# Kernel optimization log

Measured on AMD Instinct MI355X. Metric: run time of the kernel, lower is better.

## Reference

```python
"""Hybrid decoder trunk: 4 interleaved layers alternating (A) gated linear attention (GLA, chunked) and (B) sliding-window grouped-query attention with per-head attention sinks and ALiBi. Every layer also runs a 4-head cross-attention into 256 memory tokens, and every layer is followed by a squared-ReLU MLP.

Inputs:  x (BATCH, SEQ, D_MODEL) float32, mem (BATCH, 256, D_MODEL) float32, plus parameters.
Output:  (BATCH, SEQ, D_MODEL) float32 (after the final RMSNorm).
"""
import jax, jax.numpy as jnp
from jax import lax

D_MODEL = 2048
BATCH = 4
SEQ = 4096
DEPTH = 4

MEM_LEN = 256
N_MIXERS = 2
N_GLA_LAYERS = (DEPTH + 1) // 2
N_SWA_LAYERS = DEPTH // 2
RMS_EPS = 1e-5
NEG_INF = -1e30

X_HEADS = 4
X_HEAD_DIM = D_MODEL // 16
X_WIDTH = X_HEADS * X_HEAD_DIM

MIX_WIDTH = D_MODEL

GLA_HEADS = 4
GLA_DK = D_MODEL // 8
GLA_DV = (MIX_WIDTH - X_WIDTH) // GLA_HEADS
GLA_K = GLA_HEADS * GLA_DK
GLA_V = GLA_HEADS * GLA_DV
GLA_GATE_RANK = 16
GLA_TAU = 16.0
GLA_CHUNK = 64
GLA_IN = 2 * GLA_K + 2 * GLA_V + GLA_GATE_RANK + X_WIDTH

SWA_HEAD_DIM = 64
SWA_Q_HEADS = (MIX_WIDTH - X_WIDTH) // SWA_HEAD_DIM
SWA_GROUP = 8
SWA_KV_HEADS = SWA_Q_HEADS // SWA_GROUP
SWA_WINDOW = 128
SWA_BLOCK = SWA_WINDOW
SWA_IN = SWA_Q_HEADS * SWA_HEAD_DIM + 2 * SWA_KV_HEADS * SWA_HEAD_DIM + X_WIDTH

D_FF = 4 * D_MODEL


def rmsnorm(x, g):
    xf = x.astype(jnp.float32)
    y = xf * lax.rsqrt(jnp.mean(xf * xf, axis=-1, keepdims=True) + RMS_EPS)
    return (y * g.astype(jnp.float32)).astype(x.dtype)


def alibi_slopes(n):
    return jnp.exp2(-8.0 * jnp.arange(1, n + 1, dtype=jnp.float32) / n)


def gla_mixer(q, k, v, gate_lr, w_gate_up, b_gate):
    dt = v.dtype
    B, S = q.shape[0], q.shape[1]
    C = GLA_CHUNK
    n = S // C
    pre = (gate_lr @ w_gate_up + b_gate).astype(jnp.float32)
    log_a = jax.nn.log_sigmoid(pre) / GLA_TAU
    log_a = log_a.reshape(B, n, C, GLA_HEADS, GLA_DK)
    qc = q.astype(jnp.float32).reshape(B, n, C, GLA_HEADS, GLA_DK) * (GLA_DK ** -0.5)
    kc = k.astype(jnp.float32).reshape(B, n, C, GLA_HEADS, GLA_DK)
    vc = v.astype(jnp.float32).reshape(B, n, C, GLA_HEADS, GLA_DV)
    b = jnp.cumsum(log_a, axis=2)
    b_last = b[:, :, -1:]
    q_in = qc * jnp.exp(b)
    k_in = kc * jnp.exp(-b)
    k_out = kc * jnp.exp(b_last - b)
    causal = jnp.tril(jnp.ones((C, C), dtype=bool))
    A = jnp.einsum('bnihd,bnjhd->bnhij', q_in, k_in)
    A = jnp.where(causal, A, 0.0)
    o_intra = jnp.einsum('bnhij,bnjhv->bnihv', A, vc)

    def step(state, xs):
        q_n, k_n, v_n, decay_n = xs
        o_n = jnp.einsum('bihd,bhdv->bihv', q_n, state)
        state = decay_n[..., None] * state + jnp.einsum('bjhd,bjhv->bhdv', k_n, v_n)
        return state, o_n

    xs = (jnp.moveaxis(q_in, 1, 0), jnp.moveaxis(k_out, 1, 0), jnp.moveaxis(vc, 1, 0),
          jnp.moveaxis(jnp.exp(b_last[:, :, 0]), 1, 0))
    state0 = jnp.zeros((B, GLA_HEADS, GLA_DK, GLA_DV), jnp.float32)
    _, o_inter = lax.scan(step, state0, xs)
    o = o_intra + jnp.moveaxis(o_inter, 0, 1)
    return o.reshape(B, S, GLA_HEADS, GLA_DV).astype(dt)


def swa_sink_mixer(q, k, v, sinks):
    B, S = q.shape[0], q.shape[1]
    L = SWA_BLOCK
    n = S // L
    qb = q.reshape(B, n, L, SWA_KV_HEADS, SWA_GROUP, SWA_HEAD_DIM)
    pad = ((0, 0), (L, 0), (0, 0), (0, 0))
    kp = jnp.pad(k, pad).reshape(B, n + 1, L, SWA_KV_HEADS, SWA_HEAD_DIM)
    vp = jnp.pad(v, pad).reshape(B, n + 1, L, SWA_KV_HEADS, SWA_HEAD_DIM)
    kb = jnp.concatenate([kp[:, :-1], kp[:, 1:]], axis=2)
    vb = jnp.concatenate([vp[:, :-1], vp[:, 1:]], axis=2)
    s = jnp.einsum('bnqkgd,bnckd->bnkgqc', qb, kb).astype(jnp.float32) * (SWA_HEAD_DIM ** -0.5)
    qpos = jnp.arange(L)[:, None] + L
    kpos = jnp.arange(2 * L)[None, :]
    dist = (qpos - kpos)
    key_abs = (jnp.arange(n)[:, None] - 1) * L + jnp.arange(2 * L)[None, :]
    mask = ((dist >= 0) & (dist < SWA_WINDOW))[None] & (key_abs >= 0)[:, None, :]
    slopes = alibi_slopes(SWA_Q_HEADS).reshape(SWA_KV_HEADS, SWA_GROUP)
    s = s - slopes[:, :, None, None] * dist.astype(jnp.float32)
    s = jnp.where(mask[:, None, None], s, NEG_INF)
    sink = sinks.astype(jnp.float32).reshape(SWA_KV_HEADS, SWA_GROUP)[:, :, None, None]
    m = jnp.maximum(jnp.max(s, axis=-1, keepdims=True), sink)
    p = jnp.exp(s - m)
    probs = p / (jnp.sum(p, axis=-1, keepdims=True) + jnp.exp(sink - m))
    o = jnp.einsum('bnkgqc,bnckd->bnqkgd', probs.astype(v.dtype), vb)
    return o.reshape(B, S, SWA_Q_HEADS * SWA_HEAD_DIM)


def memory_attention(xq, mk, mv):
    s = jnp.einsum('bshd,bmhd->bhsm', xq, mk).astype(jnp.float32) * (X_HEAD_DIM ** -0.5)
    p = jax.nn.softmax(s, axis=-1)
    o = jnp.einsum('bhsm,bmhd->bshd', p.astype(mv.dtype), mv)
    return o.reshape(xq.shape[0], xq.shape[1], X_WIDTH)


def squared_relu_mlp(h, w_up, w_down):
    return jnp.square(jax.nn.relu(h @ w_up)) @ w_down


def setup_inputs(seed: int = 0) -> dict:
    key = jax.random.key(seed)
    ks = jax.random.split(key, 16)
    f32 = jnp.float32

    def w(k, shape, fan_in):
        return jax.random.normal(k, shape, f32) * (fan_in ** -0.5)

    def gain(k, shape):
        return 1.0 + 0.02 * jax.random.normal(k, shape, f32)

    return {
        'x': jax.random.normal(ks[0], (BATCH, SEQ, D_MODEL), f32),
        'mem': jax.random.normal(ks[1], (BATCH, MEM_LEN, D_MODEL), f32),
        'mem_norm_g': gain(ks[2], (D_MODEL,)),
        'attn_norm_g': gain(ks[3], (DEPTH, D_MODEL)),
        'w_in_gla': w(ks[4], (N_GLA_LAYERS, D_MODEL, GLA_IN), D_MODEL),
        'w_gate_up': w(ks[5], (N_GLA_LAYERS, GLA_GATE_RANK, GLA_K), GLA_GATE_RANK),
        'b_gate': 0.1 * jax.random.normal(ks[6], (N_GLA_LAYERS, GLA_K), f32),
        'gla_out_norm_g': gain(ks[7], (N_GLA_LAYERS, GLA_DV)),
        'w_in_swa': w(ks[8], (N_SWA_LAYERS, D_MODEL, SWA_IN), D_MODEL),
        'sinks': 0.5 * jax.random.normal(ks[9], (N_SWA_LAYERS, SWA_Q_HEADS), f32),
        'w_mem_kv': w(ks[10], (DEPTH, D_MODEL, 2 * X_WIDTH), D_MODEL),
        'w_out': w(ks[11], (DEPTH, MIX_WIDTH, D_MODEL), MIX_WIDTH),
        'mlp_norm_g': gain(ks[12], (DEPTH, D_MODEL)),
        'w_up': w(ks[13], (DEPTH, D_MODEL, D_FF), D_MODEL),
        'w_down': w(ks[14], (DEPTH, D_FF, D_MODEL), D_FF),
        'final_norm_g': gain(ks[15], (D_MODEL,)),
    }


def reference(x, mem, mem_norm_g, attn_norm_g, w_in_gla, w_gate_up, b_gate, gla_out_norm_g,
              w_in_swa, sinks, w_mem_kv, w_out, mlp_norm_g, w_up, w_down, final_norm_g):
    B, S = x.shape[0], x.shape[1]
    M = mem.shape[1]
    mem_n = rmsnorm(mem, mem_norm_g)
    gla_split = [GLA_K, 2 * GLA_K, 2 * GLA_K + GLA_V, 2 * GLA_K + 2 * GLA_V,
                 2 * GLA_K + 2 * GLA_V + GLA_GATE_RANK]
    q_w = SWA_Q_HEADS * SWA_HEAD_DIM
    kv_w = SWA_KV_HEADS * SWA_HEAD_DIM
    swa_split = [q_w, q_w + kv_w, q_w + 2 * kv_w]
    for i in range(DEPTH):
        h = rmsnorm(x, attn_norm_g[i])
        mkv = mem_n @ w_mem_kv[i]
        mk = mkv[..., :X_WIDTH].reshape(B, M, X_HEADS, X_HEAD_DIM)
        mv = mkv[..., X_WIDTH:].reshape(B, M, X_HEADS, X_HEAD_DIM)
        if i % N_MIXERS == 0:
            j = i // N_MIXERS
            proj = h @ w_in_gla[j]
            q, k, v, g_out, g_lr, xq = jnp.split(proj, gla_split, axis=-1)
            o = gla_mixer(q.reshape(B, S, GLA_HEADS, GLA_DK), k.reshape(B, S, GLA_HEADS, GLA_DK),
                          v.reshape(B, S, GLA_HEADS, GLA_DV), g_lr, w_gate_up[j], b_gate[j])
            o = rmsnorm(o, gla_out_norm_g[j]) * jax.nn.silu(g_out.reshape(B, S, GLA_HEADS, GLA_DV))
            o_mix = o.reshape(B, S, GLA_V)
        else:
            j = i // N_MIXERS
            proj = h @ w_in_swa[j]
            q, k, v, xq = jnp.split(proj, swa_split, axis=-1)
            o_mix = swa_sink_mixer(q.reshape(B, S, SWA_KV_HEADS, SWA_GROUP, SWA_HEAD_DIM),
                                   k.reshape(B, S, SWA_KV_HEADS, SWA_HEAD_DIM),
                                   v.reshape(B, S, SWA_KV_HEADS, SWA_HEAD_DIM), sinks[j])
        o_mem = memory_attention(xq.reshape(B, S, X_HEADS, X_HEAD_DIM), mk, mv)
        x = x + jnp.concatenate([o_mix, o_mem], axis=-1) @ w_out[i]
        x = x + squared_relu_mlp(rmsnorm(x, mlp_norm_g[i]), w_up[i], w_down[i])
    return rmsnorm(x, final_norm_g)
```

## Files before the change

### kernel.hip

```cpp
#include <hip/hip_runtime.h>
#include <hip/hip_cooperative_groups.h>
#include <cstdio>
#include <cstdint>
namespace cg = cooperative_groups;
#ifndef MK_MULTI
#define MK_MULTI 0
#endif
constexpr int NPHASES = 26;
#ifndef STG_BF
#define STG_BF 90u
#endif
#ifndef STG_RES
#define STG_RES 90u
#endif
namespace pg8 {
#define PG8_LAS __attribute__((address_space(3)))
typedef unsigned short bf16_t;
typedef short bf16x8 __attribute__((ext_vector_type(8)));
typedef float f32x4 __attribute__((ext_vector_type(4)));
typedef unsigned u32x4 __attribute__((ext_vector_type(4)));
constexpr int BM = 256, BK = 64, HALF = 128, HTB = HALF * BK * 2  , STAGE_BYTES = 8 * HTB, NXCD = 8, WGM = 8;

__host__ __device__ __forceinline__ int lds_byte(int r, int c) { const int st = (r >> 4) * 2 + (c >> 5), rr = r & 15, cc = c & 31, ob = rr * 64 + cc * 2; return st * 1024 + (ob ^ (((ob >> 9) & 1) << 5)); }
__host__ __device__ __forceinline__ void stage_rc(int b, int& R, int& C) { const int st = b / 1024, sb = b % 1024, swz = sb ^ (((sb >> 9) & 1) << 5); R = (st >> 1) * 16 + swz / 64; C = (st & 1) * 32 + (swz % 64) / 2; }
// ... 16 lines not shown
};

__device__ __forceinline__ unsigned cvt_pk_bf16(float lo, float hi) { unsigned r; asm volatile("v_cvt_pk_bf16_f32 %0, %1, %2" : "=v"(r) : "v"(lo), "v"(hi)); return r; }
typedef float f32x2 __attribute__((ext_vector_type(2)));
__device__ __forceinline__ float row_rstd(const float* part, int row, int fq) {
    const f32x4 a = *(const f32x4*)(part + (size_t)row * 32 + 8 * fq), b = *(const f32x4*)(part + (size_t)row * 32 + 8 * fq + 4);
    float s = ((a[0] + a[1]) + (a[2] + a[3])) + ((b[0] + b[1]) + (b[2] + b[3]));
    s += __shfl_xor(s, 16); s += __shfl_xor(s, 32);
    return 1.0f / sqrtf(s * (1.0f / 2048.0f) + 1e-5f); }
template <int ACT  > struct EpiBf16 {
    static constexpr bool PERM = true, AFTER_DRAIN = false;
    bf16_t* O; int ldc; const float* ssq;
    __device__ __forceinline__ void operator()(const f32x4 (&acc)[2][2][4][2], const Unit& u, int wr, int wc, int fr, int fq) const {
        const int row0 = u.pm * BM + wr * 64 + fr; const int col0 = u.pn * BM + wc * 32 + 8 * fq;
#pragma unroll
        for (int ai = 0; ai < 2; ++ai)
#pragma unroll
            for (int m = 0; m < 4; ++m) { const int row = row0 + ai * HALF + m * 16; bf16_t* rowp = O + (size_t)row * ldc + col0;
                const float rs = ssq ? row_rstd(ssq, row, fq) : 1.0f;
#pragma unroll
                for (int bj = 0; bj < 2; ++bj) { f32x4 v0 = acc[ai][bj][m][0] * rs, v1 = acc[ai][bj][m][1] * rs;
                    if (ACT == 2) { const f32x4 z = (f32x4){0.f, 0.f, 0.f, 0.f}; v0 = __builtin_elementwise_max(v0, z); v1 = __builtin_elementwise_max(v1, z); v0 = v0 * v0; v1 = v1 * v1; }
                    u32x4 w; w.x = cvt_pk_bf16(v0[0], v0[1]); w.y = cvt_pk_bf16(v0[2], v0[3]); w.z = cvt_pk_bf16(v1[0], v1[1]); w.w = cvt_pk_bf16(v1[2], v1[3]);
                    *(u32x4*)(rowp + bj * HALF) = w; } }
    }
};
struct EpiRes {
    static constexpr bool PERM = true, AFTER_DRAIN = false;
    bf16_t* x; int ldc; float* ssq;
    __device__ __forceinline__ void operator()(const f32x4 (&acc)[2][2][4][2], const Unit& u, int wr, int wc, int fr, int fq) const {
        const int col0 = u.pn * BM + wc * 32 + 8 * fq;
        u32x4 b2[2][4][2];
#pragma unroll
        for (int ai = 0; ai < 2; ++ai)
#pragma unroll
            for (int m = 0; m < 4; ++m)
#pragma unroll
                for (int bj = 0; bj < 2; ++bj) b2[ai][m][bj] = *(const u32x4*)(x + (size_t)(u.pm * BM + ai * HALF + wr * 64 + m * 16 + fr) * ldc + col0 + bj * HALF);
#pragma unroll
        for (int ai = 0; ai < 2; ++ai) {
#pragma unroll
            for (int m = 0; m < 4; ++m) { const int row = u.pm * BM + ai * HALF + wr * 64 + m * 16 + fr; const size_t off = (size_t)row * ldc + col0;
                float s = 0.f;
#pragma unroll
                for (int bj = 0; bj < 2; ++bj) { const u32x4 bb = b2[ai][m][bj];
                    f32x4 v0, v1; v0[0] = __uint_as_float(bb.x << 16); v0[1] = __uint_as_float(bb.x & 0xffff0000u); v0[2] = __uint_as_float(bb.y << 16); v0[3] = __uint_as_float(bb.y & 0xffff0000u);
                    v1[0] = __uint_as_float(bb.z << 16); v1[1] = __uint_as_float(bb.z & 0xffff0000u); v1[2] = __uint_as_float(bb.w << 16); v1[3] = __uint_as_float(bb.w & 0xffff0000u);
                    v0 = v0 + acc[ai][bj][m][0]; v1 = v1 + acc[ai][bj][m][1];
                    u32x4 w; w.x = cvt_pk_bf16(v0[0], v0[1]); w.y = cvt_pk_bf16(v0[2], v0[3]); w.z = cvt_pk_bf16(v1[0], v1[1]); w.w = cvt_pk_bf16(v1[2], v1[3]); *(u32x4*)(x + off + bj * HALF) = w;
                    s += (v0[0] * v0[0] + v0[1] * v0[1]) + (v0[2] * v0[2] + v0[3] * v0[3]) + (v1[0] * v1[0] + v1[1] * v1[1]) + (v1[2] * v1[2] + v1[3] * v1[3]); }
                s += __shfl_xor(s, 16); s += __shfl_xor(s, 32); if (fq == 0) ssq[(size_t)row * 32 + u.pn * 4 + wc] = s; }
            asm volatile("" ::: "memory"); }
    }
};
template <class Epi, class Sched, bool ALIGN_EPI = false, bool SP2 = false>
__device__ __forceinline__ void gemm_phase(PG8_LAS unsigned char* lds, const Gemm g, const Sched& S, const Epi& E) {
    int tid_ = threadIdx.x; asm volatile("" : "+v"(tid_));
    const int tid = tid_, wid = __builtin_amdgcn_readfirstlane(tid >> 6), lane = tid & 63, wr = wid >> 2, wc = wid & 3, fr = lane & 15, fq = lane >> 4;
    const int K = g.K, nt = K / BK;
    unsigned voffA[2], voffB[2];
#pragma unroll
    for (int i = 0; i < 2; ++i) { int R, C; stage_rc(tid * 16 + i * 8192, R, C); const int Rb = Epi::PERM ? ((R & ~31) + perm32(R & 31)) : R;
        voffA[i] = (unsigned)(R * K + C) * 2u; voffB[i] = (unsigned)(Rb * K + C) * 2u; }
    const size_t kstep = (size_t)(BK * 2);
    const size_t hstep = (size_t)HALF * K * 2;
    const size_t tstep = 2 * hstep;
    const unsigned ldsw = (unsigned)wid * 1024u;
    const int aoff = lds_byte(wr * 64 + fr, fq * 8), boff = lds_byte(wc * 32 + fr, fq * 8);
#define PG8_SA(b, h) (((b) * 2 + (h)) * HTB)
#define PG8_SB(b, h) ((4 + (b) * 2 + (h)) * HTB)
#define PG8_STAGE(bufoff, gbase, voff) do { _Pragma("unroll") for (int _i = 0; _i < 2; ++_i) \
        __builtin_amdgcn_global_load_lds((const unsigned*)((const char*)(gbase) + (voff)[_i]), (PG8_LAS unsigned*)(lds + (bufoff) + ldsw + _i * 8192), 16, 0, 0); } while (0)
#define PG8_LDA(dst, b, h) do { _Pragma("unroll") for (int m = 0; m < 4; ++m) _Pragma("unroll") for (int k = 0; k < 2; ++k) dst[m][k] = *(const PG8_LAS bf16x8*)(lds + PG8_SA(b, h) + aoff + m * 2048 + k * 1024); } while (0)
#define PG8_LDB(dst, b, h) do { _Pragma("unroll") for (int n = 0; n < 2; ++n) _Pragma("unroll") for (int k = 0; k < 2; ++k) dst[n][k] = *(const PG8_LAS bf16x8*)(lds + PG8_SB(b, h) + boff + n * 2048 + k * 1024); } while (0)
#define PG8_MMA(ai, bj, At, Bt) do { __builtin_amdgcn_s_setprio(1); _Pragma("unroll") for (int m = 0; m < 4; ++m) _Pragma("unroll") for (int n = 0; n < 2; ++n) _Pragma("unroll") for (int k = 0; k < 2; ++k) \
        acc[ai][bj][m][n] = __builtin_amdgcn_mfma_f32_16x16x32_bf16(Bt[n][k], At[m][k], acc[ai][bj][m][n], 0, 0, 0); __builtin_amdgcn_s_setprio(0); } while (0)
#define PG8_WAIT_V(n) asm volatile("s_waitcnt vmcnt(" #n ")" ::: "memory")
#define PG8_WAIT_L(n) asm volatile("s_waitcnt lgkmcnt(" #n ")" ::: "memory")
#define PG8_BAR __builtin_amdgcn_s_barrier()
#define PG8_SCHED __builtin_amdgcn_sched_barrier(0)
    Unit cur, nxt; int ui = 0;
    if (!S.next(0, cur)) return;
    f32x4 acc[2][2][4][2];
#pragma unroll
    for (int a = 0; a < 2; ++a)
#pragma unroll
        for (int b = 0; b < 2; ++b)
#pragma unroll
            for (int m = 0; m < 4; ++m)
#pragma unroll
                for (int n = 0; n < 2; ++n) acc[a][b][m][n] = (f32x4){0.f, 0.f, 0.f, 0.f};
    bf16x8 At[4][2], B0[2][2], B1[2][2];
    const char* cA = (const char*)g.A + (size_t)cur.pm * tstep; const char* cB = (const char*)g.Bt + (size_t)cur.pn * tstep;
    S.a_ready(cur);
    if constexpr (SP2) {
        PG8_STAGE(PG8_SB(0, 0), cB, voffB); PG8_STAGE(PG8_SB(0, 1), cB + hstep, voffB); PG8_STAGE(PG8_SA(0, 0), cA, voffA); PG8_STAGE(PG8_SA(0, 1), cA + hstep, voffA);
        if (wr == 1) PG8_BAR;
        PG8_WAIT_V(2); PG8_BAR;
        PG8_STAGE(PG8_SB(1, 0), cB + kstep, voffB); PG8_STAGE(PG8_SA(1, 0), cA + kstep, voffA); PG8_STAGE(PG8_SB(1, 1), cB + hstep + kstep, voffB);
        PG8_WAIT_V(6); PG8_BAR;
    } else {
        PG8_STAGE(PG8_SB(0, 0), cB, voffB); PG8_STAGE(PG8_SA(0, 0), cA, voffA); PG8_STAGE(PG8_SB(0, 1), cB + hstep, voffB); PG8_STAGE(PG8_SA(0, 1), cA + hstep, voffA);
        if (wr == 1) PG8_BAR;
        PG8_WAIT_V(4); PG8_BAR;
        PG8_STAGE(PG8_SB(1, 0), cB + kstep, voffB); PG8_STAGE(PG8_SA(1, 0), cA + kstep, voffA); PG8_STAGE(PG8_SB(1, 1), cB + hstep + kstep, voffB);
        PG8_WAIT_V(6); PG8_BAR;
// ... 45 lines not shown
#pragma unroll
                for (int m = 0; m < 4; ++m)
#pragma unroll
                    for (int n = 0; n < 2; ++n) acc[a][b][m][n] = (f32x4){0.f, 0.f, 0.f, 0.f};
        cur = nxt; cA = nA; cB = nB; ++ui;
        if constexpr (ALIGN_EPI) { if (wr == 1) PG8_BAR; }
    }
    PG8_WAIT_V(0);
    if constexpr (!ALIGN_EPI) { if (wr == 0) PG8_BAR; }
    PG8_BAR;
    if constexpr (Epi::AFTER_DRAIN) { E.fused(acc, cur, wr, wc, fr, fq, lds, wid, lane); S.done(cur); }
#undef PG8_SA
#undef PG8_SB
#undef PG8_STAGE
#undef PG8_LDA
#undef PG8_LDB
#undef PG8_MMA
#undef PG8_WAIT_V
#undef PG8_WAIT_L
#undef PG8_BAR
#undef PG8_SCHED
}
}

constexpr int NWAVES = 8, NTHR = 512;
constexpr int BATCH = 4, SEQ = 4096, D = 2048, MTOK = BATCH * SEQ, MEMLEN = 256, MROWS = BATCH * MEMLEN, FF = 8192;
constexpr int GLA_IN = 5648, GLA_NP = 5888, SWA_IN = 2432, SWA_NP = 2560;
constexpr int G_Q = 0, G_K = 1024, G_V = 2048, G_GO = 3584, G_LR = 5120, G_XQ = 5136;
constexpr int S_Q = 0, S_K = 1536, S_V = 1728, S_XQ = 1920;
constexpr float RMS_EPS = 1e-5f;
constexpr size_t MiB = 1u << 20;
constexpr size_t WS_CTL = 0, CTL_BYTES = 64 * 1024;
constexpr size_t WS_WGLA = 1 * MiB;
constexpr size_t WS_WSWA = WS_WGLA + 46 * MiB;
constexpr size_t WS_WMKV = WS_WSWA + 20 * MiB;
constexpr size_t WS_WOUT = WS_WMKV + 16 * MiB;
constexpr size_t WS_WUP  = WS_WOUT + 32 * MiB;
constexpr size_t WS_WDN  = WS_WUP + 128 * MiB;
constexpr size_t WS_XN   = WS_WDN + 128 * MiB;
constexpr size_t WS_PROJ = WS_XN + 64 * MiB;
constexpr size_t WS_CAT  = WS_PROJ + 184 * MiB;
constexpr size_t WS_MEMN = WS_CAT + 64 * MiB;
constexpr size_t WS_MKV  = WS_MEMN + 4 * MiB;
constexpr size_t WS_HB   = WS_MKV + 8 * MiB;
constexpr size_t WS_KOT  = WS_HB;
constexpr size_t WS_VT   = WS_KOT + 32 * MiB;
constexpr size_t WS_GA   = WS_VT + 48 * MiB;
constexpr size_t WS_DEC  = WS_GA + 8 * MiB;
constexpr size_t WS_ORAW = WS_DEC + 1 * MiB;
constexpr size_t WS_QIN  = WS_ORAW + 48 * MiB;
constexpr size_t WS_SSQ  = WS_HB + 256 * MiB;
constexpr size_t WS_END  = WS_SSQ + 4 * MiB;
static_assert(WS_QIN + 32 * MiB <= WS_HB + 256 * MiB, "GLA scratch fits under the MLP hidden buffer");
constexpr int LDS_BYTES = 147456;

#define LAS __attribute__((address_space(3)))
typedef unsigned short bf16;
typedef unsigned v4u __attribute__((ext_vector_type(4)));
typedef unsigned v2u __attribute__((ext_vector_type(2)));
typedef float f32x4 __attribute__((ext_vector_type(4)));
typedef float f32x16 __attribute__((ext_vector_type(16)));
typedef short bf16x8 __attribute__((ext_vector_type(8)));
typedef short s16x4 __attribute__((ext_vector_type(4)));
typedef LAS unsigned char* ldsp;

__device__ __forceinline__ unsigned pk2(float lo, float hi) {
    typedef float f2_t __attribute__((ext_vector_type(2))); typedef __bf16 b2_t __attribute__((ext_vector_type(2)));
    const f2_t v = {lo, hi}; const b2_t b = __builtin_convertvector(v, b2_t); return __builtin_bit_cast(unsigned, b); }
__device__ __forceinline__ float bf2f(unsigned short v) { return __uint_as_float((unsigned)v << 16); }
__device__ __forceinline__ float bflo(unsigned w) { return __uint_as_float(w << 16); }
__device__ __forceinline__ float bfhi(unsigned w) { return __uint_as_float(w & 0xffff0000u); }
__device__ __forceinline__ f32x16 mfma32(bf16x8 a, bf16x8 b, f32x16 c) { return __builtin_amdgcn_mfma_f32_32x32x16_bf16(a, b, c, 0, 0, 0); }
__device__ __forceinline__ f32x4 mfma16(bf16x8 a, bf16x8 b, f32x4 c) { return __builtin_amdgcn_mfma_f32_16x16x32_bf16(a, b, c, 0, 0, 0); }
__device__ __forceinline__ int crow(int reg, int h) { return (reg & 3) + 8 * (reg >> 2) + 4 * h; }
template <int S> __device__ __forceinline__ bf16x8 pack8(const f32x16& x) {
    v4u p; p.x = pk2(x[8 * S], x[8 * S + 1]); p.y = pk2(x[8 * S + 2], x[8 * S + 3]); p.z = pk2(x[8 * S + 4], x[8 * S + 5]); p.w = pk2(x[8 * S + 6], x[8 * S + 7]);
    return __builtin_bit_cast(bf16x8, p); }
__device__ __forceinline__ float wave_sum(float v) {
#pragma unroll
    for (int o = 1; o < 64; o <<= 1) v += __shfl_xor(v, o);
    return v; }

struct Args { const float* in[16]; float* out; unsigned char* ws; int ph_lo, ph_hi; };

struct Frame {
    ldsp lds; int tid, lane, wave, G, bid;
    const float* const* in;
    float* out; unsigned char* ws;
};

__device__ __forceinline__ void transpose_item(Frame& F, const float* W, int K, int N, bf16* WT, int kb, int nb, const float* gk = nullptr) {
    const int l = F.tid & 63, kg = F.tid >> 6, k0 = kb * 64, n0 = nb * 256;
    const bool inb = (n0 + 4 * l) < N;
    f32x4 v[2][4];
#pragma unroll
    for (int rep = 0; rep < 2; ++rep)
#pragma unroll
        for (int kk = 0; kk < 4; ++kk) v[rep][kk] = inb ? *(const f32x4*)(W + (size_t)(k0 + 4 * (kg + 8 * rep) + kk) * N + n0 + 4 * l) : (f32x4){0.f, 0.f, 0.f, 0.f};
    if (gk) {
#pragma unroll
        for (int rep = 0; rep < 2; ++rep) { const f32x4 gg = *(const f32x4*)(gk + k0 + 4 * (kg + 8 * rep)); v[rep][0] = v[rep][0] * gg.x; v[rep][1] = v[rep][1] * gg.y; v[rep][2] = v[rep][2] * gg.z; v[rep][3] = v[rep][3] * gg.w; } }
#pragma unroll
    for (int rep = 0; rep < 2; ++rep) { const int kq = kg + 8 * rep;
#pragma unroll
        for (int i = 0; i < 4; ++i) { const int n = 4 * l + i; v2u w; w.x = pk2(v[rep][0][i], v[rep][1][i]); w.y = pk2(v[rep][2][i], v[rep][3][i]);
            *(LAS v2u*)(F.lds + n * 128 + (((kq >> 1) ^ (l & 7)) * 16) + (kq & 1) * 8) = w; } }
    __syncthreads();
// ... 205 lines not shown
    __syncthreads();
    float cum[32]; float run = 0.f;
#pragma unroll
    for (int t = 0; t < 32; ++t) { const LAS f32x4* g4 = (const LAS f32x4*)(glr + (half * 32 + t) * 16); float pre = bg;
#pragma unroll
        for (int r4 = 0; r4 < 4; ++r4) { const f32x4 g = g4[r4]; pre += g.x * wg[4 * r4] + g.y * wg[4 * r4 + 1] + g.z * wg[4 * r4 + 2] + g.w * wg[4 * r4 + 3]; }
        run += log_sigmoid(pre) * 0.0625f; cum[t] = run; }
    tot[half * 256 + d] = run;
    __syncthreads();
    const float off = half ? tot[d] : 0.f, blast = tot[d] + tot[256 + d];
    const float elast = __expf(blast);
    unsigned kow[16];
#pragma unroll
    for (int t = 0; t < 32; ++t) { const float bb = cum[t] + off; const int tok = half * 32 + t;
        const float qv = bf2f(*(const LAS bf16*)(qs + tok * QP + d * 2)), kvv = bf2f(*(const LAS bf16*)(ks + tok * QP + d * 2));
        const float eb = __expf(bb), ki = kvv * __builtin_amdgcn_rcpf(eb);
        const unsigned qk = pk2(qv * 0.0625f * eb, ki);
        *(LAS bf16*)(qs + tok * QP + d * 2) = (bf16)(qk & 0xffff); *(LAS bf16*)(ks + tok * QP + d * 2) = (bf16)(qk >> 16);
        const unsigned kob = pk2(ki * elast, 0.f) & 0xffff;
        if (t & 1) kow[t >> 1] |= kob << 16; else kow[t >> 1] = kob; }
    { v4u* dst = (v4u*)(KOT + ((size_t)item * 256 + d) * 64 + half * 32);
#pragma unroll
      for (int q = 0; q < 4; ++q) dst[q] = (v4u){kow[4 * q], kow[4 * q + 1], kow[4 * q + 2], kow[4 * q + 3]}; }
    if (half == 0) DEC[(size_t)item * 256 + d] = elast;
    __syncthreads();
#pragma unroll
    for (int q = 0; q < 4; ++q) { const int p = F.tid + 512 * q; *(v4u*)((bf16*)(F.ws + WS_QIN) + (row0 + (p >> 5)) * 1024 + hh * 256 + 8 * (p & 31)) = *(const LAS v4u*)(qs + (p >> 5) * QP + (p & 31) * 16); }
    {
        const int lr = F.lane & 15, lq = F.lane >> 4;
#pragma unroll
        for (int tt = 0; tt < 2; ++tt) { const int tile = 2 * F.wave + tt, ti = tile >> 2, tj = tile & 3;
            f32x4 acc = (f32x4){0.f, 0.f, 0.f, 0.f};
#pragma unroll
            for (int kk = 0; kk < 8; ++kk) { const bf16x8 a = *(const LAS bf16x8*)(qs + (16 * ti + lr) * QP + (32 * kk + 8 * lq) * 2), bb = *(const LAS bf16x8*)(ks + (16 * tj + lr) * QP + (32 * kk + 8 * lq) * 2);
                acc = mfma16(a, bb, acc); }
#pragma unroll
            for (int rg = 0; rg < 4; ++rg) { const int i = 16 * ti + 4 * lq + rg, j = 16 * tj + lr; const float v = (j <= i) ? acc[rg] : 0.f;
                GA[(size_t)item * 4096 + i * 64 + j] = (bf16)(pk2(v, 0.f) & 0xffff); } }
    }
    if (F.tid < 384) { const int e = F.tid; v4u* dst = (v4u*)(VT + ((size_t)item * 384 + e) * 64);
#pragma unroll
        for (int c8 = 0; c8 < 8; ++c8) { unsigned w[4];
#pragma unroll
            for (int k2 = 0; k2 < 4; ++k2) { const unsigned lo = *(const LAS bf16*)(vt + (8 * c8 + 2 * k2) * VTP + e * 2), hi = *(const LAS bf16*)(vt + (8 * c8 + 2 * k2 + 1) * VTP + e * 2); w[k2] = lo | (hi << 16); }
            dst[c8] = (v4u){w[0], w[1], w[2], w[3]}; } }
    __syncthreads();
}
#define BAR_L() do { asm volatile("s_waitcnt lgkmcnt(0)" ::: "memory"); __builtin_amdgcn_s_barrier(); asm volatile("" ::: "memory"); } while (0)
__device__ __forceinline__ void gla_scan_item(Frame& F, const int sitem) {
    const int sixth = sitem % 6, hh = (sitem / 6) & 3, b = sitem / 24;
    const bf16* QIN = (const bf16*)(F.ws + WS_QIN); const bf16* KOT = (const bf16*)(F.ws + WS_KOT); const bf16* VT = (const bf16*)(F.ws + WS_VT); const bf16* GA = (const bf16*)(F.ws + WS_GA);
    const float* DEC = (const float*)(F.ws + WS_DEC); bf16* ORAW = (bf16*)(F.ws + WS_ORAW);
    constexpr int QP = 528, TP = 144;
    const ldsp Qs = F.lds, Kt = F.lds + 33792, As = F.lds + 70656, Vs = F.lds + 79872, Dc = F.lds + 98304, Xs = F.lds + 99328;
    if (F.wave >= 4) {
        int lt = F.tid - 256; asm volatile("" : "+v"(lt));
        const unsigned oq = (unsigned)((lt >> 5) * 1024 + 8 * (lt & 31)), o8 = (unsigned)(8 * lt), od = (unsigned)(4 * lt);
        const ldsp wq = Qs + (lt >> 5) * QP + (lt & 31) * 16, wk = Kt + (lt >> 3) * TP + (lt & 7) * 16, wa = As + (lt >> 3) * TP + (lt & 7) * 16, wv = Vs + (lt >> 3) * TP + (lt & 7) * 16;
#define GLA_LOAD(R, nn) do { const int it4_ = ((b * 64 + (nn)) * 4 + hh); \
        const bf16* qb_ = QIN + ((size_t)b * SEQ + (nn) * 64) * 1024 + hh * 256; const bf16* kb_ = KOT + (size_t)it4_ * 16384; const bf16* ab_ = GA + (size_t)it4_ * 4096; \
        const bf16* vb_ = VT + ((size_t)it4_ * 384 + sixth * 64) * 64; const float* db_ = DEC + (size_t)it4_ * 256; \
        _Pragma("unroll") for (int q = 0; q < 8; ++q) R##q[q] = *(const v4u*)(qb_ + q * 8192 + oq); \
        _Pragma("unroll") for (int q = 0; q < 8; ++q) R##k[q] = *(const v4u*)(kb_ + q * 2048 + o8); \
        _Pragma("unroll") for (int q = 0; q < 2; ++q) R##a[q] = *(const v4u*)(ab_ + q * 2048 + o8); \
        _Pragma("unroll") for (int q = 0; q < 2; ++q) R##v[q] = *(const v4u*)(vb_ + q * 2048 + o8); \
        if (lt < 64) R##d = *(const v4u*)(db_ + od); } while (0)
#define GLA_STORE(R) do { \
        _Pragma("unroll") for (int q = 0; q < 8; ++q) *(LAS v4u*)(wq + q * 8 * QP) = R##q[q]; \
        _Pragma("unroll") for (int q = 0; q < 8; ++q) *(LAS v4u*)(wk + q * 32 * TP) = R##k[q]; \
        _Pragma("unroll") for (int q = 0; q < 2; ++q) *(LAS v4u*)(wa + q * 32 * TP) = R##a[q]; \
        _Pragma("unroll") for (int q = 0; q < 2; ++q) *(LAS v4u*)(wv + q * 32 * TP) = R##v[q]; \
        if (lt < 64) *(LAS v4u*)(Dc + lt * 16) = R##d; } while (0)
        v4u Aq[8], Ak[8], Aa[2], Av[2], Ad = (v4u){0u, 0u, 0u, 0u}, Bq[8], Bk[8], Ba[2], Bv[2], Bd = (v4u){0u, 0u, 0u, 0u};
        GLA_LOAD(A, 0); GLA_LOAD(B, 1);
#pragma unroll 1
        for (int n = 0; n < 64; n += 2) {
            GLA_STORE(A); BAR_L(); if (n + 2 < 64) GLA_LOAD(A, n + 2); BAR_L();
            GLA_STORE(B); BAR_L(); if (n + 3 < 64) GLA_LOAD(B, n + 3); BAR_L();
        }
#undef GLA_LOAD
#undef GLA_STORE
    } else {
        int ln_ = F.lane; asm volatile("" : "+v"(ln_));
        const int r = ln_ & 31, h = ln_ >> 5, w = F.wave, dvs = w & 1, dkh = (w >> 1) & 1;
        const int tm = 32 * dkh, to = 32 - tm;
        f32x16 S[4];
#pragma unroll
        for (int kt = 0; kt < 4; ++kt)
#pragma unroll
            for (int i = 0; i < 16; ++i) S[kt][i] = 0.f;
#pragma unroll 1
        for (int n = 0; n < 64; ++n) {
            BAR_L();
            bf16x8 xs[4][2];
#pragma unroll
            for (int kt = 0; kt < 4; ++kt) { xs[kt][0] = pack8<0>(S[kt]); xs[kt][1] = pack8<1>(S[kt]); }
            { f32x16 oo;
#pragma unroll
              for (int i = 0; i < 16; ++i) oo[i] = 0.f;
#pragma unroll
              for (int kt = 0; kt < 4; ++kt) {
                  const ldsp qp = Qs + (to + r) * QP + (128 * dkh + 32 * kt + 4 * h) * 2;
                  const s16x4 a0 = *(const LAS s16x4*)(qp), a1 = *(const LAS s16x4*)(qp + 16), b0 = *(const LAS s16x4*)(qp + 32), b1 = *(const LAS s16x4*)(qp + 48);
                  oo = mfma32(__builtin_shufflevector(a0, a1, 0, 1, 2, 3, 4, 5, 6, 7), xs[kt][0], oo); oo = mfma32(__builtin_shufflevector(b0, b1, 0, 1, 2, 3, 4, 5, 6, 7), xs[kt][1], oo); }
              const ldsp xw = Xs + w * 4096 + ln_ * 16;
#pragma unroll
              for (int g4 = 0; g4 < 4; ++g4) *(LAS f32x4*)(xw + g4 * 1024) = (f32x4){oo[4 * g4], oo[4 * g4 + 1], oo[4 * g4 + 2], oo[4 * g4 + 3]}; }
            f32x16 om;
#pragma unroll
            for (int i = 0; i < 16; ++i) om[i] = 0.f;
#pragma unroll
            for (int kt = 0; kt < 4; ++kt) {
                const ldsp qp = Qs + (tm + r) * QP + (128 * dkh + 32 * kt + 4 * h) * 2;
                const s16x4 a0 = *(const LAS s16x4*)(qp), a1 = *(const LAS s16x4*)(qp + 16), b0 = *(const LAS s16x4*)(qp + 32), b1 = *(const LAS s16x4*)(qp + 48);
                om = mfma32(__builtin_shufflevector(a0, a1, 0, 1, 2, 3, 4, 5, 6, 7), xs[kt][0], om); om = mfma32(__builtin_shufflevector(b0, b1, 0, 1, 2, 3, 4, 5, 6, 7), xs[kt][1], om); }
            bf16x8 vf[4];
#pragma unroll
            for (int sp = 0; sp < 4; ++sp) vf[sp] = *(const LAS bf16x8*)(Vs + (32 * dvs + r) * TP + (16 * sp + 8 * h) * 2);
#pragma unroll
            for (int sp = 0; sp < 4; ++sp) if (sp < 2 + 2 * dkh) { const bf16x8 af = *(const LAS bf16x8*)(As + (tm + r) * TP + (16 * sp + 8 * h) * 2); om = mfma32(af, vf[sp], om); }
#pragma unroll
            for (int kt = 0; kt < 4; ++kt) {
#pragma unroll
                for (int g = 0; g < 4; ++g) { const f32x4 dd = *(const LAS f32x4*)(Dc + (128 * dkh + 32 * kt + 8 * g + 4 * h) * 4);
                    S[kt][4 * g] *= dd.x; S[kt][4 * g + 1] *= dd.y; S[kt][4 * g + 2] *= dd.z; S[kt][4 * g + 3] *= dd.w; }
#pragma unroll
                for (int sp = 0; sp < 4; ++sp) { const bf16x8 kf = *(const LAS bf16x8*)(Kt + (128 * dkh + 32 * kt + r) * TP + (16 * sp + 8 * h) * 2); S[kt] = mfma32(kf, vf[sp], S[kt]); }
            }
            BAR_L();
            { const ldsp xr = Xs + (w ^ 2) * 4096 + ln_ * 16;
              bf16* ob = ORAW + ((size_t)b * SEQ + n * 64 + tm + 4 * h) * 1536 + hh * 384 + sixth * 64 + 32 * dvs + r;
#pragma unroll
              for (int g4 = 0; g4 < 4; ++g4) { const f32x4 p = *(const LAS f32x4*)(xr + g4 * 1024);
#pragma unroll
                  for (int i = 0; i < 4; ++i) ob[(size_t)(i + 8 * g4) * 1536] = (bf16)(pk2(om[4 * g4 + i] + p[i], 0.f) & 0xffff); } }
        }
    }
    BAR_L();
}
__device__ __forceinline__ void gla_post_phase(Frame& F, const int jl) {
    const bf16* P = (const bf16*)(F.ws + WS_PROJ); const bf16* ORAW = (const bf16*)(F.ws + WS_ORAW); bf16* CAT = (bf16*)(F.ws + WS_CAT);
    const int gw = F.bid * NWAVES + F.wave, NGW = F.G * NWAVES, lane = F.lane, hh = lane >> 4, l16 = lane & 15;
    const float* gn = F.in[7] + jl * 384;
    for (int m = gw; m < MTOK; m += NGW) {
        v4u ov[3], gv[3];
#pragma unroll
        for (int k = 0; k < 3; ++k) { const int e0 = hh * 384 + 128 * k + 8 * l16; ov[k] = *(const v4u*)(ORAW + (size_t)m * 1536 + e0); gv[k] = *(const v4u*)(P + (size_t)m * GLA_NP + G_GO + e0); }
        float x[3][8]; float ss = 0.f;
#pragma unroll
        for (int k = 0; k < 3; ++k) { x[k][0] = bflo(ov[k].x); x[k][1] = bfhi(ov[k].x); x[k][2] = bflo(ov[k].y); x[k][3] = bfhi(ov[k].y); x[k][4] = bflo(ov[k].z); x[k][5] = bfhi(ov[k].z); x[k][6] = bflo(ov[k].w); x[k][7] = bfhi(ov[k].w);
#pragma unroll
            for (int e = 0; e < 8; ++e) ss += x[k][e] * x[k][e]; }
        ss += __shfl_xor(ss, 1); ss += __shfl_xor(ss, 2); ss += __shfl_xor(ss, 4); ss += __shfl_xor(ss, 8);
        const float rstd = 1.0f / sqrtf(ss * (1.f / 384.f) + RMS_EPS);
#pragma unroll
        for (int k = 0; k < 3; ++k) { const int e0 = 128 * k + 8 * l16;
            const f32x4 g0 = *(const f32x4*)(gn + e0), g1 = *(const f32x4*)(gn + e0 + 4);
            const float gq[8] = {bflo(gv[k].x), bfhi(gv[k].x), bflo(gv[k].y), bfhi(gv[k].y), bflo(gv[k].z), bfhi(gv[k].z), bflo(gv[k].w), bfhi(gv[k].w)};
            const float gg[8] = {g0.x, g0.y, g0.z, g0.w, g1.x, g1.y, g1.z, g1.w};
            float y[8];
#pragma unroll
            for (int e = 0; e < 8; ++e) y[e] = x[k][e] * rstd * gg[e] * gq[e] * __builtin_amdgcn_rcpf(1.f + __expf(-gq[e]));
            *(v4u*)(CAT + (size_t)m * D + hh * 384 + e0) = (v4u){pk2(y[0], y[1]), pk2(y[2], y[3]), pk2(y[4], y[5]), pk2(y[6], y[7])}; }
    }
}

#ifdef NO_GEMM_RES
#define GEMM_CALL_RES if (0)
#else
#define GEMM_CALL_RES
#endif
#ifdef NO_GEMM
#define GEMM_CALL if (0)
#else
#define GEMM_CALL
#endif
constexpr int MISC_OFF = LDS_BYTES - 128;
#define RLX_AGENT __ATOMIC_RELAXED, __HIP_MEMORY_SCOPE_AGENT
#define XB_TMO      128
#define XB_XCNT(j)  (256  + 64 * (j))
#define XB_XSUB(j)  (1280 + 64 * (j))
#define XB_XGEN(j)  (2304 + 64 * (j))
#define XB_TOP      3328
#define XB_TOPGEN   3392
#define XCD_BAR_WORDS 3456
#define XB_SPIN_CAP (1u << 18)

__device__ __forceinline__ unsigned xb_ld(unsigned* p)              { return __hip_atomic_load(p, __ATOMIC_RELAXED, __HIP_MEMORY_SCOPE_AGENT); }
__device__ __forceinline__ unsigned xb_add(unsigned* p, unsigned v) { return __hip_atomic_fetch_add(p, v, __ATOMIC_RELAXED, __HIP_MEMORY_SCOPE_AGENT); }
__device__ __forceinline__ unsigned xb_xcc_id() { return (unsigned)__builtin_amdgcn_s_getreg((3 << 11) | 20) & 0xFu; }
#define XB_SPIN(cond, bar) do { unsigned _sp = 0; while (cond) { __builtin_amdgcn_s_sleep(1); \
// ... 113 lines not shown
 } else { for (int u = F.bid - 96; u < 256; u += F.G - 96) {
#ifndef NO_MEM
 mem_unit(F, layer, GLA_NP, G_XQ, u);
#endif
 }
                    convert_weights(F, 1 + jl, F.bid - 96, F.G - 96); } }
                else { for (int it = F.bid; it < 96; it += F.G) {
#ifndef NO_SCAN
 gla_scan_item(F, it);
#endif
 } for (int u = F.bid; u < 256; u += F.G) {
#ifndef NO_MEM
 mem_unit(F, layer, GLA_NP, G_XQ, u);
#endif
 } convert_weights(F, 1 + jl, F.bid, F.G); }
            PH_END
            PH_BEGIN
#ifndef NO_POST
 gla_post_phase(F, jl);
#ifdef PROBE_POST2
 gla_post_phase(F, jl);
#endif
#endif
 PH_END
        } else {
            PH_BEGIN
#ifdef PROBE_SWA2
#pragma unroll 1
              for (int rep_ = 0; rep_ < 2; ++rep_) { if (rep_) xcd_barrier(bar);
#endif
                for (int u = F.bid; u < 768; u += F.G) {
#ifndef NO_SWA
 swa_unit(F, jl, u);
#endif
 }
                for (int u = F.bid; u < 256; u += F.G) {
#ifndef NO_MEM
 mem_unit(F, layer, SWA_NP, S_XQ, u);
#endif
 }
#ifdef PROBE_SWA2
              }
#endif
            PH_END
        }
        PH_BEGIN { pg8::Gemm g{CAT, (const bf16*)(F.ws + WS_WOUT) + (size_t)layer * D * D, MTOK, D, D}; pg8::StaticOrder S; S.init(MTOK, D, F.G, F.bid, 4);
            pg8::EpiRes E{XN, D, SSQ + (size_t)MTOK * 32}; GEMM_CALL_RES pg8::gemm_phase<pg8::EpiRes, pg8::StaticOrder, true, true>(F.lds, g, S, E); }
        PH_END
        PH_BEGIN
#ifdef PROBE_UP2
#pragma unroll 1
          for (int rep_ = 0; rep_ < 2; ++rep_) { if (rep_) xcd_barrier(bar);
#endif
          { pg8::Gemm g{XN, (const bf16*)(F.ws + WS_WUP) + (size_t)layer * FF * D, MTOK, FF, D}; pg8::StaticOrder S; S.init(MTOK, FF, F.G, F.bid);
            pg8::EpiBf16<2> E{HB, FF, SSQ + (size_t)MTOK * 32}; GEMM_CALL pg8::gemm_phase<pg8::EpiBf16<2>, pg8::StaticOrder, true, true>(F.lds, g, S, E); }
#ifdef PROBE_UP2
          }
#endif
        PH_END
        PH_BEGIN { pg8::Gemm g{HB, (const bf16*)(F.ws + WS_WDN) + (size_t)layer * D * FF, MTOK, D, FF}; pg8::StaticOrder S; S.init(MTOK, D, F.G, F.bid, 4);
            pg8::EpiRes E{XN, D, SSQ}; GEMM_CALL_RES pg8::gemm_phase<pg8::EpiRes, pg8::StaticOrder, true, true>(F.lds, g, S, E); }
        PH_END
    }
    PH_BEGIN { const int gw = F.bid * NWAVES + F.wave, NGW = F.G * NWAVES;
        for (int m = gw; m < MTOK; m += NGW) { const v4u* xr = (const v4u*)(XN + (size_t)m * D) + F.lane; const f32x4* gr = (const f32x4*)F.in[15]; f32x4* o = (f32x4*)(F.out + (size_t)m * D);
            v4u v[4]; float s = 0.f;
#pragma unroll
            for (int j = 0; j < 4; ++j) { v[j] = xr[64 * j]; const float a0 = bflo(v[j].x), a1 = bfhi(v[j].x), a2 = bflo(v[j].y), a3 = bfhi(v[j].y), a4 = bflo(v[j].z), a5 = bfhi(v[j].z), a6 = bflo(v[j].w), a7 = bfhi(v[j].w);
                s += (a0 * a0 + a1 * a1) + (a2 * a2 + a3 * a3) + (a4 * a4 + a5 * a5) + (a6 * a6 + a7 * a7); }
            const float rstd = 1.0f / sqrtf(wave_sum(s) * (1.f / D) + RMS_EPS);
#pragma unroll
            for (int j = 0; j < 4; ++j) { const int c4 = 2 * (F.lane + 64 * j); const f32x4 g0 = gr[c4], g1 = gr[c4 + 1];
                o[c4] = (f32x4){bflo(v[j].x) * rstd * g0.x, bfhi(v[j].x) * rstd * g0.y, bflo(v[j].y) * rstd * g0.z, bfhi(v[j].y) * rstd * g0.w};
                o[c4 + 1] = (f32x4){bflo(v[j].z) * rstd * g1.x, bfhi(v[j].z) * rstd * g1.y, bflo(v[j].w) * rstd * g1.z, bfhi(v[j].w) * rstd * g1.w}; } } } PH_END
#undef PH_BEGIN
#undef PH_END
}

extern "C" void kernel_launch(void* const* d_in, const int* in_sizes, int n_in, void* d_out, int out_size, void* d_ws, size_t ws_size, hipStream_t stream) {
    static int grid = 0;
    if (grid == 0) {
        if (n_in != 16 || out_size != MTOK * D || ws_size < WS_END) { fprintf(stderr, "kernel_launch: unexpected problem shape (n_in %d, out %d, ws %zu < %zu)\n", n_in, out_size, ws_size, (size_t)WS_END); grid = -1; return; }
        int dev = 0, cus = 0, per_cu = 0;
        (void)hipGetDevice(&dev); (void)hipDeviceGetAttribute(&cus, hipDeviceAttributeMultiprocessorCount, dev);
        if (hipFuncSetAttribute((const void*)fwd_megakernel, hipFuncAttributeMaxDynamicSharedMemorySize, LDS_BYTES) != hipSuccess) { fprintf(stderr, "kernel_launch: hipFuncSetAttribute failed\n"); grid = -1; return; }
        if (hipOccupancyMaxActiveBlocksPerMultiprocessor(&per_cu, (const void*)fwd_megakernel, NTHR, LDS_BYTES) != hipSuccess || per_cu < 1) { fprintf(stderr, "kernel_launch: occupancy query failed (%d)\n", per_cu); per_cu = 1; (void)hipGetLastError(); }
        grid = cus * per_cu;
        if (grid <= 0) { grid = -1; return; }
    }
    if (grid < 0) return;
    if (hipMemsetAsync((char*)d_ws + WS_CTL, 0, CTL_BYTES, stream) != hipSuccess) { fprintf(stderr, "kernel_launch: hipMemsetAsync failed\n"); return; }
    Args a{};
    for (int i = 0; i < 16; ++i) a.in[i] = (const float*)d_in[i];
    a.out = (float*)d_out; a.ws = (unsigned char*)d_ws;
#if MK_MULTI
    for (int p = 0; p < NPHASES; ++p) { a.ph_lo = p; a.ph_hi = p + 1; hipLaunchKernelGGL(fwd_megakernel, dim3(grid), dim3(NTHR), LDS_BYTES, stream, a); }
#else
    a.ph_lo = 0; a.ph_hi = NPHASES;
    void* kargs[] = {&a};
    const hipError_t e = hipLaunchCooperativeKernel((const void*)fwd_megakernel, dim3(grid), dim3(NTHR), kargs, LDS_BYTES, stream);
    if (e != hipSuccess) fprintf(stderr, "kernel_launch: cooperative launch failed: %s (grid %d)\n", hipGetErrorString(e), grid);
#endif
}
```

Baseline: 6.263 ms.

## Restructure GLA scan so all eight waves compute instead of producer/consumer split

```diff
diff --git a/kernel.hip b/kernel.hip
--- a/kernel.hip
+++ b/kernel.hip
@@ -92,6 +92,20 @@
                 s += __shfl_xor(s, 16); s += __shfl_xor(s, 32); if (fq == 0) ssq[(size_t)row * 32 + u.pn * 4 + wc] = s; }
             asm volatile("" ::: "memory"); }
     }
+};
+struct EpiNull {
+    static constexpr bool PERM = true, AFTER_DRAIN = false; float* sink;
+    __device__ __forceinline__ void operator()(const f32x4 (&acc)[2][2][4][2], const Unit& u, int wr, int wc, int fr, int fq) const {
+        float s = 0.f;
+#pragma unroll
+        for (int ai = 0; ai < 2; ++ai)
+#pragma unroll
+            for (int bj = 0; bj < 2; ++bj)
+#pragma unroll
+                for (int m = 0; m < 4; ++m)
+#pragma unroll
+                    for (int n = 0; n < 2; ++n) s += acc[ai][bj][m][n][0] + acc[ai][bj][m][n][1] + acc[ai][bj][m][n][2] + acc[ai][bj][m][n][3];
+        if (s == 1.2345e30f) sink[0] = s; }
 };
 template <class Epi, class Sched, bool ALIGN_EPI = false, bool SP2 = false>
 __device__ __forceinline__ void gemm_phase(PG8_LAS unsigned char* lds, const Gemm g, const Sched& S, const Epi& E) {
@@ -243,7 +257,7 @@
 constexpr size_t WS_SSQ  = WS_HB + 256 * MiB;
 constexpr size_t WS_END  = WS_SSQ + 4 * MiB;
 static_assert(WS_QIN + 32 * MiB <= WS_HB + 256 * MiB, "GLA scratch fits under the MLP hidden buffer");
-constexpr int LDS_BYTES = 147456;
+constexpr int LDS_BYTES = 163840;
 
 #define LAS __attribute__((address_space(3)))
 typedef unsigned short bf16;
@@ -555,91 +569,87 @@
     const bf16* QIN = (const bf16*)(F.ws + WS_QIN); const bf16* KOT = (const bf16*)(F.ws + WS_KOT); const bf16* VT = (const bf16*)(F.ws + WS_VT); const bf16* GA = (const bf16*)(F.ws + WS_GA);
     const float* DEC = (const float*)(F.ws + WS_DEC); bf16* ORAW = (bf16*)(F.ws + WS_ORAW);
     constexpr int QP = 528, TP = 144;
-    const ldsp Qs = F.lds, Kt = F.lds + 33792, As = F.lds + 70656, Vs = F.lds + 79872, Dc = F.lds + 98304, Xs = F.lds + 99328;
-    if (F.wave >= 4) {
-        int lt = F.tid - 256; asm volatile("" : "+v"(lt));
-        const unsigned oq = (unsigned)((lt >> 5) * 1024 + 8 * (lt & 31)), o8 = (unsigned)(8 * lt), od = (unsigned)(4 * lt);
-        const ldsp wq = Qs + (lt >> 5) * QP + (lt & 31) * 16, wk = Kt + (lt >> 3) * TP + (lt & 7) * 16, wa = As + (lt >> 3) * TP + (lt & 7) * 16, wv = Vs + (lt >> 3) * TP + (lt & 7) * 16;
-#define GLA_LOAD(R, nn) do { const int it4_ = ((b * 64 + (nn)) * 4 + hh); \
+    const ldsp Qs = F.lds, Kt = F.lds + 33792, As = F.lds + 70656, Vs = F.lds + 79872, Dc = F.lds + 89088, Xs = F.lds + 90112;
+    const int tid = F.tid, lane = F.lane, r = lane & 31, h = lane >> 5, w = F.wave, dvs = w & 1, dkq = w >> 1;
+    const unsigned oq = (unsigned)((tid >> 5) * 1024 + 8 * (tid & 31)), o8 = (unsigned)(8 * tid), od = (unsigned)(4 * tid);
+    v4u rq[4], rk[4], ra, rv, rd = (v4u){0u, 0u, 0u, 0u};
+#define GLA_LOAD(nn) do { const int it4_ = ((b * 64 + (nn)) * 4 + hh); \
         const bf16* qb_ = QIN + ((size_t)b * SEQ + (nn) * 64) * 1024 + hh * 256; const bf16* kb_ = KOT + (size_t)it4_ * 16384; const bf16* ab_ = GA + (size_t)it4_ * 4096; \
         const bf16* vb_ = VT + ((size_t)it4_ * 384 + sixth * 64) * 64; const float* db_ = DEC + (size_t)it4_ * 256; \
-        _Pragma("unroll") for (int q = 0; q < 8; ++q) R##q[q] = *(const v4u*)(qb_ + q * 8192 + oq); \
-        _Pragma("unroll") for (int q = 0; q < 8; ++q) R##k[q] = *(const v4u*)(kb_ + q * 2048 + o8); \
-        _Pragma("unroll") for (int q = 0; q < 2; ++q) R##a[q] = *(const v4u*)(ab_ + q * 2048 + o8); \
-        _Pragma("unroll") for (int q = 0; q < 2; ++q) R##v[q] = *(const v4u*)(vb_ + q * 2048 + o8); \
-        if (lt < 64) R##d = *(const v4u*)(db_ + od); } while (0)
-#define GLA_STORE(R) do { \
-        _Pragma("unroll") for (int q = 0; q < 8; ++q) *(LAS v4u*)(wq + q * 8 * QP) = R##q[q]; \
-        _Pragma("unroll") for (int q = 0; q < 8; ++q) *(LAS v4u*)(wk + q * 32 * TP) = R##k[q]; \
-        _Pragma("unroll") for (int q = 0; q < 2; ++q) *(LAS v4u*)(wa + q * 32 * TP) = R##a[q]; \
-        _Pragma("unroll") for (int q = 0; q < 2; ++q) *(LAS v4u*)(wv + q * 32 * TP) = R##v[q]; \
-        if (lt < 64) *(LAS v4u*)(Dc + lt * 16) = R##d; } while (0)
-        v4u Aq[8], Ak[8], Aa[2], Av[2], Ad = (v4u){0u, 0u, 0u, 0u}, Bq[8], Bk[8], Ba[2], Bv[2], Bd = (v4u){0u, 0u, 0u, 0u};
-        GLA_LOAD(A, 0); GLA_LOAD(B, 1);
+        _Pragma("unroll") for (int q = 0; q < 4; ++q) rq[q] = *(const v4u*)(qb_ + q * 16384 + oq); \
+        _Pragma("unroll") for (int q = 0; q < 4; ++q) rk[q] = *(const v4u*)(kb_ + q * 4096 + o8); \
+        ra = *(const v4u*)(ab_ + o8); rv = *(const v4u*)(vb_ + o8); \
+        if (tid < 64) rd = *(const v4u*)(db_ + od); } while (0)
+    f32x16 S[2];
+#pragma unroll
+    for (int kt = 0; kt < 2; ++kt)
+#pragma unroll
+        for (int i = 0; i < 16; ++i) S[kt][i] = 0.f;
+    GLA_LOAD(0);
+    const ldsp wq = Qs + (tid >> 5) * QP + (tid & 31) * 16, wk = Kt + (tid >> 3) * TP + (tid & 7) * 16, wa = As + (tid >> 3) * TP + (tid & 7) * 16, wv = Vs + (tid >> 3) * TP + (tid & 7) * 16;
+    const int dk0 = 64 * dkq;
 #pragma unroll 1
-        for (int n = 0; n < 64; n += 2) {
-            GLA_STORE(A); BAR_L(); if (n + 2 < 64) GLA_LOAD(A, n + 2); BAR_L();
-            GLA_STORE(B); BAR_L(); if (n + 3 < 64) GLA_LOAD(B, n + 3); BAR_L();
+    for (int n = 0; n < 64; ++n) {
+#pragma unroll
+        for (int q = 0; q < 4; ++q) *(LAS v4u*)(wq + q * 16 * QP) = rq[q];
+#pragma unroll
+        for (int q = 0; q < 4; ++q) *(LAS v4u*)(wk + q * 64 * TP) = rk[q];
+        *(LAS v4u*)(wa) = ra; *(LAS v4u*)(wv) = rv;
+        if (tid < 64) *(LAS v4u*)(Dc + tid * 16) = rd;
+        BAR_L();
+        if (n + 1 < 64) GLA_LOAD(n + 1);
+        bf16x8 xs[2][2];
+#pragma unroll
+        for (int kt = 0; kt < 2; ++kt) { xs[kt][0] = pack8<0>(S[kt]); xs[kt][1] = pack8<1>(S[kt]); }
+        f32x16 oT[2];
+#pragma unroll
+        for (int tt = 0; tt < 2; ++tt) {
+#pragma unroll
+            for (int i = 0; i < 16; ++i) oT[tt][i] = 0.f;
+#pragma unroll
+            for (int kt = 0; kt < 2; ++kt) { const ldsp qp = Qs + (32 * tt + r) * QP + (dk0 + 32 * kt + 4 * h) * 2;
+                const s16x4 a0 = *(const LAS s16x4*)(qp), a1 = *(const LAS s16x4*)(qp + 16), b0 = *(const LAS s16x4*)(qp + 32), b1 = *(const LAS s16x4*)(qp + 48);
+                oT[tt] = mfma32(__builtin_shufflevector(a0, a1, 0, 1, 2, 3, 4, 5, 6, 7), xs[kt][0], oT[tt]); oT[tt] = mfma32(__builtin_shufflevector(b0, b1, 0, 1, 2, 3, 4, 5, 6, 7), xs[kt][1], oT[tt]); }
         }
+        bf16x8 vf[4];
+#pragma unroll
+        for (int sp = 0; sp < 4; ++sp) vf[sp] = *(const LAS bf16x8*)(Vs + (32 * dvs + r) * TP + (16 * sp + 8 * h) * 2);
+        if (dkq == 0) {
+#pragma unroll
+            for (int sp = 0; sp < 2; ++sp) { const bf16x8 af = *(const LAS bf16x8*)(As + r * TP + (16 * sp + 8 * h) * 2); oT[0] = mfma32(af, vf[sp], oT[0]); }
+        } else if (dkq == 1) {
+#pragma unroll
+            for (int sp = 0; sp < 2; ++sp) { const bf16x8 af = *(const LAS bf16x8*)(As + (32 + r) * TP + (16 * sp + 8 * h) * 2); oT[1] = mfma32(af, vf[sp], oT[1]); }
+        } else if (dkq == 2) {
+#pragma unroll
+            for (int sp = 2; sp < 4; ++sp) { const bf16x8 af = *(const LAS bf16x8*)(As + (32 + r) * TP + (16 * sp + 8 * h) * 2); oT[1] = mfma32(af, vf[sp], oT[1]); }
+        }
+        { const ldsp xw = Xs + w * 8192 + lane * 16;
+#pragma unroll
+          for (int tt = 0; tt < 2; ++tt)
+#pragma unroll
+            for (int g4 = 0; g4 < 4; ++g4) *(LAS f32x4*)(xw + tt * 4096 + g4 * 1024) = (f32x4){oT[tt][4 * g4], oT[tt][4 * g4 + 1], oT[tt][4 * g4 + 2], oT[tt][4 * g4 + 3]}; }
+#pragma unroll
+        for (int kt = 0; kt < 2; ++kt) {
+#pragma unroll
+            for (int g = 0; g < 4; ++g) { const f32x4 dd = *(const LAS f32x4*)(Dc + (dk0 + 32 * kt + 8 * g + 4 * h) * 4);
+                S[kt][4 * g] *= dd.x; S[kt][4 * g + 1] *= dd.y; S[kt][4 * g + 2] *= dd.z; S[kt][4 * g + 3] *= dd.w; }
+#pragma unroll
+            for (int sp = 0; sp < 4; ++sp) { const bf16x8 kf = *(const LAS bf16x8*)(Kt + (dk0 + 32 * kt + r) * TP + (16 * sp + 8 * h) * 2); S[kt] = mfma32(kf, vf[sp], S[kt]); }
+        }
+        BAR_L();
+        {
+          const int tt = dkq >> 1;
+          bf16* ob = ORAW + ((size_t)b * SEQ + n * 64 + 32 * tt + 4 * h) * 1536 + hh * 384 + sixth * 64 + 32 * dvs + r;
+#pragma unroll
+          for (int gg = 0; gg < 2; ++gg) { const int g4 = 2 * (dkq & 1) + gg; const ldsp xr = Xs + dvs * 8192 + tt * 4096 + g4 * 1024 + lane * 16;
+              const f32x4 p0 = *(const LAS f32x4*)(xr), p1 = *(const LAS f32x4*)(xr + 2 * 8192), p2 = *(const LAS f32x4*)(xr + 4 * 8192), p3 = *(const LAS f32x4*)(xr + 6 * 8192);
+              const f32x4 sm = (p0 + p1) + (p2 + p3);
+#pragma unroll
+              for (int i = 0; i < 4; ++i) ob[(size_t)(i + 8 * g4) * 1536] = (bf16)(pk2(sm[i], 0.f) & 0xffff); } }
+    }
+    BAR_L();
 #undef GLA_LOAD
-#undef GLA_STORE
-    } else {
-        int ln_ = F.lane; asm volatile("" : "+v"(ln_));
-        const int r = ln_ & 31, h = ln_ >> 5, w = F.wave, dvs = w & 1, dkh = (w >> 1) & 1;
-        const int tm = 32 * dkh, to = 32 - tm;
-        f32x16 S[4];
-#pragma unroll
-        for (int kt = 0; kt < 4; ++kt)
-#pragma unroll
-            for (int i = 0; i < 16; ++i) S[kt][i] = 0.f;
-#pragma unroll 1
-        for (int n = 0; n < 64; ++n) {
-            BAR_L();
-            bf16x8 xs[4][2];
-#pragma unroll
-            for (int kt = 0; kt < 4; ++kt) { xs[kt][0] = pack8<0>(S[kt]); xs[kt][1] = pack8<1>(S[kt]); }
-            { f32x16 oo;
-#pragma unroll
-              for (int i = 0; i < 16; ++i) oo[i] = 0.f;
-#pragma unroll
-              for (int kt = 0; kt < 4; ++kt) {
-                  const ldsp qp = Qs + (to + r) * QP + (128 * dkh + 32 * kt + 4 * h) * 2;
-                  const s16x4 a0 = *(const LAS s16x4*)(qp), a1 = *(const LAS s16x4*)(qp + 16), b0 = *(const LAS s16x4*)(qp + 32), b1 = *(const LAS s16x4*)(qp + 48);
-                  oo = mfma32(__builtin_shufflevector(a0, a1, 0, 1, 2, 3, 4, 5, 6, 7), xs[kt][0], oo); oo = mfma32(__builtin_shufflevector(b0, b1, 0, 1, 2, 3, 4, 5, 6, 7), xs[kt][1], oo); }
-              const ldsp xw = Xs + w * 4096 + ln_ * 16;
-#pragma unroll
-              for (int g4 = 0; g4 < 4; ++g4) *(LAS f32x4*)(xw + g4 * 1024) = (f32x4){oo[4 * g4], oo[4 * g4 + 1], oo[4 * g4 + 2], oo[4 * g4 + 3]}; }
-            f32x16 om;
-#pragma unroll
-            for (int i = 0; i < 16; ++i) om[i] = 0.f;
-#pragma unroll
-            for (int kt = 0; kt < 4; ++kt) {
-                const ldsp qp = Qs + (tm + r) * QP + (128 * dkh + 32 * kt + 4 * h) * 2;
-                const s16x4 a0 = *(const LAS s16x4*)(qp), a1 = *(const LAS s16x4*)(qp + 16), b0 = *(const LAS s16x4*)(qp + 32), b1 = *(const LAS s16x4*)(qp + 48);
-                om = mfma32(__builtin_shufflevector(a0, a1, 0, 1, 2, 3, 4, 5, 6, 7), xs[kt][0], om); om = mfma32(__builtin_shufflevector(b0, b1, 0, 1, 2, 3, 4, 5, 6, 7), xs[kt][1], om); }
-            bf16x8 vf[4];
-#pragma unroll
-            for (int sp = 0; sp < 4; ++sp) vf[sp] = *(const LAS bf16x8*)(Vs + (32 * dvs + r) * TP + (16 * sp + 8 * h) * 2);
-#pragma unroll
-            for (int sp = 0; sp < 4; ++sp) if (sp < 2 + 2 * dkh) { const bf16x8 af = *(const LAS bf16x8*)(As + (tm + r) * TP + (16 * sp + 8 * h) * 2); om = mfma32(af, vf[sp], om); }
-#pragma unroll
-            for (int kt = 0; kt < 4; ++kt) {
-#pragma unroll
-                for (int g = 0; g < 4; ++g) { const f32x4 dd = *(const LAS f32x4*)(Dc + (128 * dkh + 32 * kt + 8 * g + 4 * h) * 4);
-                    S[kt][4 * g] *= dd.x; S[kt][4 * g + 1] *= dd.y; S[kt][4 * g + 2] *= dd.z; S[kt][4 * g + 3] *= dd.w; }
-#pragma unroll
-                for (int sp = 0; sp < 4; ++sp) { const bf16x8 kf = *(const LAS bf16x8*)(Kt + (128 * dkh + 32 * kt + r) * TP + (16 * sp + 8 * h) * 2); S[kt] = mfma32(kf, vf[sp], S[kt]); }
-            }
-            BAR_L();
-            { const ldsp xr = Xs + (w ^ 2) * 4096 + ln_ * 16;
-              bf16* ob = ORAW + ((size_t)b * SEQ + n * 64 + tm + 4 * h) * 1536 + hh * 384 + sixth * 64 + 32 * dvs + r;
-#pragma unroll
-              for (int g4 = 0; g4 < 4; ++g4) { const f32x4 p = *(const LAS f32x4*)(xr + g4 * 1024);
-#pragma unroll
-                  for (int i = 0; i < 4; ++i) ob[(size_t)(i + 8 * g4) * 1536] = (bf16)(pk2(om[4 * g4 + i] + p[i], 0.f) & 0xffff); } }
-        }
-    }
-    BAR_L();
 }
 __device__ __forceinline__ void gla_post_phase(Frame& F, const int jl) {
     const bf16* P = (const bf16*)(F.ws + WS_PROJ); const bf16* ORAW = (const bf16*)(F.ws + WS_ORAW); bf16* CAT = (bf16*)(F.ws + WS_CAT);
@@ -859,6 +869,10 @@
 #pragma unroll 1
           for (int rep_ = 0; rep_ < 2; ++rep_) { if (rep_) xcd_barrier(bar);
 #endif
+#ifdef PROBE_UPNULL
+          { pg8::Gemm g{XN, (const bf16*)(F.ws + WS_WUP) + (size_t)layer * FF * D, MTOK, FF, D}; pg8::StaticOrder S; S.init(MTOK, FF, F.G, F.bid);
+            pg8::EpiNull E{(float*)(F.ws + WS_PROJ)}; pg8::gemm_phase<pg8::EpiNull, pg8::StaticOrder, true, true>(F.lds, g, S, E); __syncthreads(); }
+#endif
           { pg8::Gemm g{XN, (const bf16*)(F.ws + WS_WUP) + (size_t)layer * FF * D, MTOK, FF, D}; pg8::StaticOrder S; S.init(MTOK, FF, F.G, F.bid);
             pg8::EpiBf16<2> E{HB, FF, SSQ + (size_t)MTOK * 32}; GEMM_CALL pg8::gemm_phase<pg8::EpiBf16<2>, pg8::StaticOrder, true, true>(F.lds, g, S, E); }
 #ifdef PROBE_UP2
```

Result: no change. 6.226 ms (-0.6%).
